# Kernel tuning notes

Measured on AMD Instinct MI355X. Metric: run time of the kernel, lower is better.

The kernel has to match this reference:

```python
import math
import jax
import jax.numpy as jnp
from jax import lax
import numpy as np

D_MODEL = 1024
BATCH = 16
SEQ = 2048
DEPTH = 2

CTX_LEN = 256
GRID_W = 64
N_BRANCHES = 4
BRANCH_WIDTH = 512
POOL_WIDTH = 512
POOL_GROUP = 128
POOL_WINDOWS = (2, 4, 8, 16)
SSD_HEADS = 8
SSD_HEADDIM = 64
SSD_INNER = SSD_HEADS * SSD_HEADDIM
SSD_GROUPS = 2
SSD_STATE = 64
SSD_XBC = SSD_INNER + 2 * SSD_GROUPS * SSD_STATE
SSD_CONV = 5
SSD_CHUNK = 128
DIFF_HEADS = 4
DIFF_DK = 64
DIFF_DV = 2 * DIFF_DK
DIFF_QK_WIDTH = DIFF_HEADS * 2 * DIFF_DK
DIFF_V_WIDTH = DIFF_HEADS * DIFF_DV
ATTN_BLOCK = 128
ROPE_BASE = 10000.0
SGU_WIDTH = 512
SGU_GROUPS = 4
SGU_GROUP_W = SGU_WIDTH // SGU_GROUPS
SGU_CHUNK = 128
N_EXPERTS = 16
EXPERT_FF = 512
EC_CAPACITY_FACTOR = 2
LN_EPS = 1e-5
ALPHA = (2 * DEPTH) ** 0.25
BETA = (8 * DEPTH) ** -0.25
PROJ_WIDTHS = (POOL_WIDTH, SSD_INNER, SSD_XBC, 2 * SSD_HEADS, DIFF_QK_WIDTH, DIFF_QK_WIDTH, DIFF_V_WIDTH, 2 * SGU_WIDTH)
IN_COLS = sum(PROJ_WIDTHS)


def layer_norm(x, g, b):
    xf = x.astype(jnp.float32)
    mu = jnp.mean(xf, axis=-1, keepdims=True)
    var = jnp.mean(jnp.square(xf - mu), axis=-1, keepdims=True)
    return ((xf - mu) * lax.rsqrt(var + LN_EPS) * g + b).astype(x.dtype)


def rms_norm(xf, g):
    return xf * lax.rsqrt(jnp.mean(jnp.square(xf), axis=-1, keepdims=True) + LN_EPS) * g


def modulate(x, shift, scale):
    return x * (1 + scale) + shift


def flip(t):
    return jnp.flip(t, axis=1)


def pool_mix(xp, pool_w, pool_scale):
    bsz, n, _ = xp.shape
    xf = xp.astype(jnp.float32)
    cs = jnp.concatenate([jnp.zeros((bsz, 1, POOL_WIDTH), jnp.float32), jnp.cumsum(xf, axis=1)], axis=1)
    t = jnp.arange(n)
    outs = []
    for g, w in enumerate(POOL_WINDOWS):
        lo = jnp.clip(t - w // 2, 0, n)
        hi = jnp.clip(t + w // 2, 0, n)
        csg = cs[:, :, g * POOL_GROUP:(g + 1) * POOL_GROUP]
        mean = (csg[:, hi] - csg[:, lo]) / (hi - lo).astype(jnp.float32)[None, :, None]
        outs.append(mean - xf[:, :, g * POOL_GROUP:(g + 1) * POOL_GROUP])
    pooled = jnp.stack(outs, axis=2).astype(xp.dtype)
    mixed = jnp.einsum('bngc,gcd->bngd', pooled, pool_w).reshape(bsz, n, POOL_WIDTH)
    return mixed * pool_scale


def depthwise_conv(x, w, b):
    ch = x.shape[-1]
    y = lax.conv_general_dilated(x, w[:, None, :].astype(x.dtype), window_strides=(1,),
                                 padding=[(SSD_CONV // 2, SSD_CONV // 2)],
                                 dimension_numbers=('NWC', 'WIO', 'NWC'), feature_group_count=ch)
    return y + b


def ssd_prep(xbc, dt_raw, conv_w, conv_b, dt_bias):
    bsz, n, _ = xbc.shape
    xbc = jax.nn.silu(depthwise_conv(xbc, conv_w, conv_b))
    xs, bm, cm = jnp.split(xbc, [SSD_INNER, SSD_INNER + SSD_GROUPS * SSD_STATE], axis=-1)
    dt = jax.nn.softplus(dt_raw.astype(jnp.float32).reshape(bsz, n, 2, SSD_HEADS) + dt_bias.astype(jnp.float32))
    return (xs.reshape(bsz, n, SSD_HEADS, SSD_HEADDIM),
            bm.reshape(bsz, n, SSD_GROUPS, SSD_STATE),
            cm.reshape(bsz, n, SSD_GROUPS, SSD_STATE),
            dt[:, :, 0], dt[:, :, 1])


def ssd_chunked(x, dt, a_neg, bmat, cmat, init_state, with_output):
    f32 = jnp.float32
    bsz, n, nh, hp = x.shape
    nc = n // SSD_CHUNK
    rep = nh // SSD_GROUPS
    xdt = (x.astype(f32) * dt[..., None]).reshape(bsz, nc, SSD_CHUNK, nh, hp)
    a_cs = jnp.cumsum((dt * a_neg).reshape(bsz, nc, SSD_CHUNK, nh).transpose(0, 3, 1, 2), axis=-1)
    bh = jnp.repeat(bmat.astype(f32), rep, axis=2).reshape(bsz, nc, SSD_CHUNK, nh, SSD_STATE)
    ch = jnp.repeat(cmat.astype(f32), rep, axis=2).reshape(bsz, nc, SSD_CHUNK, nh, SSD_STATE)
    decay_to_end = jnp.exp(a_cs[..., -1:] - a_cs)
    chunk_states = jnp.einsum('bclhn,bhcl,bclhp->bchpn', bh, decay_to_end, xdt)
    chunk_decay = jnp.exp(a_cs[..., -1])

    def carry_step(state, inp):
        s_k, d_k = inp
        return state * d_k[:, :, None, None] + s_k, state

    final, entering = lax.scan(carry_step, init_state,
                               (jnp.moveaxis(chunk_states, 1, 0), jnp.moveaxis(chunk_decay, 2, 0)))
    if not with_output:
        return None, final
    entering = jnp.moveaxis(entering, 0, 1)
    seg = a_cs[..., :, None] - a_cs[..., None, :]
    lower = jnp.tril(jnp.ones((SSD_CHUNK, SSD_CHUNK), dtype=bool))
    lmat = jnp.exp(jnp.where(lower, seg, -jnp.inf))
    scores = jnp.einsum('bclhn,bcshn->bhcls', ch, bh) * lmat
    y = (jnp.einsum('bhcls,bcshp->bclhp', scores, xdt)
         + jnp.einsum('bclhn,bchpn,bhcl->bclhp', ch, entering, jnp.exp(a_cs)))
    return y.reshape(bsz, n, nh, hp), final


def ssd_finish(y_f, y_b, xs, z, d_skip, g):
    bsz, n = z.shape[:2]
    y = y_f + y_b + d_skip.astype(jnp.float32)[:, None] * xs.astype(jnp.float32)
    y = y.reshape(bsz, n, SSD_INNER) * jax.nn.silu(z.astype(jnp.float32))
    return rms_norm(y, g.astype(jnp.float32)).astype(z.dtype)


def rotate(x, pos):
    half = x.shape[-1] // 2
    inv = ROPE_BASE ** (-jnp.arange(half, dtype=jnp.float32) / half)
    ang = pos.astype(jnp.float32)[:, None] * inv
    cos = jnp.cos(ang)[None, :, None, :]
    sin = jnp.sin(ang)[None, :, None, :]
    xf = x.astype(jnp.float32)
    x1, x2 = xf[..., :half], xf[..., half:]
    return jnp.concatenate([x1 * cos - x2 * sin, x1 * sin + x2 * cos], axis=-1).astype(x.dtype)


def axial_rope(x, rows, cols):
    half = x.shape[-1] // 2
    return jnp.concatenate([rotate(x[..., :half], rows), rotate(x[..., half:], cols)], axis=-1)


def diff_heads(q, rows, cols, use_rope):
    bsz, n, _ = q.shape
    q = q.reshape(bsz, n, DIFF_HEADS * 2, DIFF_DK)
    if use_rope:
        q = axial_rope(q, rows, cols)
    q = q.reshape(bsz, n, DIFF_HEADS, 2, DIFF_DK).transpose(0, 2, 3, 1, 4)
    return q[:, :, 0], q[:, :, 1]


def value_heads(v):
    bsz, n, _ = v.shape
    return v.reshape(bsz, n, DIFF_HEADS, DIFF_DV).transpose(0, 2, 1, 3)


def diff_attend(q1, q2, k1, k2, v, lam):
    scale = DIFF_DK ** -0.5
    s1 = jnp.einsum('bhqd,bhkd->bhqk', q1, k1).astype(jnp.float32) * scale
    s2 = jnp.einsum('bhqd,bhkd->bhqk', q2, k2).astype(jnp.float32) * scale
    a = jax.nn.softmax(s1, axis=-1) - lam * jax.nn.softmax(s2, axis=-1)
    return jnp.einsum('bhqk,bhkd->bhqd', a.astype(v.dtype), v)


def blocked_diff_attention(q1, q2, k1, k2, v, lam):
    bsz, nh, n, dk = q1.shape
    nb = n // ATTN_BLOCK

    def blocks(q):
        return q.reshape(bsz, nh, nb, ATTN_BLOCK, dk).transpose(2, 0, 1, 3, 4)

    out = lax.map(lambda qq: diff_attend(qq[0], qq[1], k1, k2, v, lam), (blocks(q1), blocks(q2)))
    return out.transpose(1, 2, 0, 3, 4).reshape(bsz, nh, n, DIFF_DV)


def diff_head_norm(o, g, lam_init):
    bsz, nh, n, dv = o.shape
    of = rms_norm(o.astype(jnp.float32), g.astype(jnp.float32)) * (1.0 - lam_init)
    return of.transpose(0, 2, 1, 3).reshape(bsz, n, nh * dv).astype(o.dtype)


def spatial_gating(uv, ln_g, ln_b, w_s, b_s):
    bsz, n, _ = uv.shape
    u, v = jnp.split(jax.nn.gelu(uv), 2, axis=-1)
    v = layer_norm(v, ln_g, ln_b)
    vg = v.reshape(bsz, n // SGU_CHUNK, SGU_CHUNK, SGU_GROUPS, SGU_GROUP_W)
    vm = jnp.einsum('gpq,bcqgd->bcpgd', w_s, vg) + b_s.T[None, None, :, :, None]
    return u * vm.reshape(bsz, n, SGU_WIDTH)


def merge_branches(h, branches, w_gate, w_branch, w_out):
    acc = jax.nn.sigmoid(h @ w_gate[0]) * (branches[0] @ w_branch[0])
    for k in range(1, N_BRANCHES):
        acc = acc + jax.nn.sigmoid(h @ w_gate[k]) * (branches[k] @ w_branch[k])
    return acc @ w_out


def token_mixer(h_lat, h_ctx, rows, cols, layer_idx, need_ctx, w_in, conv_w, conv_b, a_log, dt_bias,
                ssd_d, ssd_norm_g, diff_lambda, diff_norm_g, pool_w, pool_scale, sgu_ln_g, sgu_ln_b,
                sgu_w, sgu_b, w_gate, w_branch, w_out):
    offsets = np.cumsum(PROJ_WIDTHS)[:-1].tolist()
    pool_l, z_l, xbc_l, dt_l, q_l, k_l, v_l, uv_l = jnp.split(h_lat @ w_in, offsets, axis=-1)
    pool_c, z_c, xbc_c, dt_c, q_c, k_c, v_c, uv_c = jnp.split(h_ctx @ w_in, offsets, axis=-1)

    y_pool_l = pool_mix(pool_l, pool_w, pool_scale)

    a_neg = -jnp.exp(a_log.astype(jnp.float32))
    xs_c, bm_c, cm_c, dtf_c, dtb_c = ssd_prep(xbc_c, dt_c, conv_w, conv_b, dt_bias)
    zero = jnp.zeros((h_ctx.shape[0], SSD_HEADS, SSD_HEADDIM, SSD_STATE), jnp.float32)
    yf_c, sf_c = ssd_chunked(xs_c, dtf_c, a_neg[0], bm_c, cm_c, zero, need_ctx)
    yb_c, sb_c = ssd_chunked(flip(xs_c), flip(dtb_c), a_neg[1], flip(bm_c), flip(cm_c), zero, need_ctx)
    xs_l, bm_l, cm_l, dtf_l, dtb_l = ssd_prep(xbc_l, dt_l, conv_w, conv_b, dt_bias)
    yf_l, _ = ssd_chunked(xs_l, dtf_l, a_neg[0], bm_l, cm_l, sf_c, True)
    yb_l, _ = ssd_chunked(flip(xs_l), flip(dtb_l), a_neg[1], flip(bm_l), flip(cm_l), sb_c, True)
    y_ssd_l = ssd_finish(yf_l, flip(yb_l), xs_l, z_l, ssd_d, ssd_norm_g)

    lam_init = 0.8 - 0.6 * math.exp(-0.3 * layer_idx)
    dl = diff_lambda.astype(jnp.float32)
    lam = jnp.exp(jnp.sum(dl[0] * dl[1])) - jnp.exp(jnp.sum(dl[2] * dl[3])) + lam_init
    q1_l, q2_l = diff_heads(q_l, rows, cols, True)
    k1_l, k2_l = diff_heads(k_l, rows, cols, True)
    k1_c, k2_c = diff_heads(k_c, rows, cols, False)
    vh_l, vh_c = value_heads(v_l), value_heads(v_c)
    k1_all = jnp.concatenate([k1_l, k1_c], axis=2)
    k2_all = jnp.concatenate([k2_l, k2_c], axis=2)
    v_all = jnp.concatenate([vh_l, vh_c], axis=2)
    y_diff_l = diff_head_norm(blocked_diff_attention(q1_l, q2_l, k1_all, k2_all, v_all, lam), diff_norm_g, lam_init)

    y_sgu_l = spatial_gating(uv_l, sgu_ln_g, sgu_ln_b, sgu_w, sgu_b)

    y_lat = merge_branches(h_lat, (y_pool_l, y_ssd_l, y_diff_l, y_sgu_l), w_gate, w_branch, w_out)
# ... rest of the reference not shown
```

## Files before the change

### kernel.hip

```cpp
#include <hip/hip_runtime.h>
#include <hip/hip_cooperative_groups.h>
#include <cstdio>
#include <cstdint>
namespace cg = cooperative_groups;

typedef unsigned short u16;
using bf16x8 = __attribute__((ext_vector_type(8))) short;
using bf16x4 = __attribute__((ext_vector_type(4))) short;
using f32x4 = __attribute__((ext_vector_type(4))) float;
using u32x4 = __attribute__((ext_vector_type(4))) unsigned;

#define DI __device__ __forceinline__
#define MFMA16(a, b, c) __builtin_amdgcn_mfma_f32_16x16x32_bf16((a), (b), (c), 0, 0, 0)

constexpr int NB = 16, SEQ = 2048, CTXL = 256, SP = 2304, NTOK = NB * SP, DM = 1024;
constexpr int HROWS = 8 * SP;
constexpr int INC = 4368, INP = 4480;
constexpr int NFFN_LAT = 65536, NFFN_ALL = 73728;
constexpr float LN_EPS = 1e-5f;
constexpr float ALPHA = 1.41421356237309515f;
constexpr int SMEM_BYTES = 81920;
constexpr int NPHASE = 2 + 2 * (2 * 5 + 7);


// ... 63 lines not shown
DI float bf2f(u16 v) { return __uint_as_float(((unsigned)v) << 16); }
DI float bflo(unsigned p) { return __uint_as_float(p << 16); }
DI float bfhi(unsigned p) { return __uint_as_float(p & 0xffff0000u); }
DI float sigmoidf_(float x) { return __builtin_amdgcn_rcpf(1.f + __expf(-x)); }
DI float siluf_(float x) { return x * __builtin_amdgcn_rcpf(1.f + __expf(-x)); }
DI float geluf_(float x) { float y = 0.7978845608028654f * (x + 0.044715f * x * x * x); float t = 1.f - 2.f * __builtin_amdgcn_rcpf(__expf(2.f * y) + 1.f); return 0.5f * x * (1.f + t); }
DI float softplusf_(float x) { return x > 20.f ? x : log1pf(__expf(x)); }
DI bf16x4 pack4(float a, float b, float c, float d) { u32x2 r = {pack2(a, b), pack2(c, d)}; return __builtin_bit_cast(bf16x4, r); }
DI bf16x4 pack4v(f32x4 v) { return pack4(v[0], v[1], v[2], v[3]); }
DI float wave_sum(float v) { for (int o = 32; o > 0; o >>= 1) v += __shfl_xor(v, o); return v; }

template <int MI, int NI, bool SWAP, bool LOWREG = false>
DI void mma_lds(const u16* As, int lda, const u16* Bs, int ldb, int ksteps, f32x4 (&acc)[MI][NI], int fr, int fq) {
  for (int ks = 0; ks < ksteps; ++ks) {
    if (LOWREG) __builtin_amdgcn_sched_barrier(0);
    bf16x8 a[MI], b[NI];
#pragma unroll
    for (int m = 0; m < MI; ++m) a[m] = *(const bf16x8*)(As + (m * 16 + fr) * lda + ks * 32 + fq * 8);
#pragma unroll
    for (int n = 0; n < NI; ++n) b[n] = *(const bf16x8*)(Bs + (n * 16 + fr) * ldb + ks * 32 + fq * 8);
#pragma unroll
    for (int m = 0; m < MI; ++m)
#pragma unroll
      for (int n = 0; n < NI; ++n) acc[m][n] = SWAP ? MFMA16(b[n], a[m], acc[m][n]) : MFMA16(a[m], b[n], acc[m][n]);
  }
}

constexpr int LDT = 72;
template <int NI, bool SWAP, bool GATHER, bool PF2 = true>
DI void gemm_main(const u16* __restrict__ A, int lda, const int* __restrict__ aidx, int arow0, const u16* __restrict__ Bt, int ldb, int brow0,
                  int K, f32x4 (&acc)[4][NI], u16* smem) {
  constexpr int BN = NI * 32;
  constexpr int NBL = BN / 32;
  const int tid = TID(), wave = tid >> 6, lane = tid & 63, fr = lane & 15, fq = lane >> 4;
  const int wr = wave >> 1, wc = wave & 1;
  u16* As = smem;
  u16* Bs = smem + 2 * 128 * LDT;
  const int lr = tid >> 3, lc = (tid & 7) * 8;
  const u16* ap[4];
#pragma unroll
  for (int i = 0; i < 4; ++i) {
    int r = arow0 + lr + 32 * i;
    size_t rr = GATHER ? (size_t)aidx[r] : (size_t)r;
    ap[i] = A + rr * lda + lc;
  }
  const u16* bp = Bt + (size_t)(brow0 + lr) * ldb + lc;
  u32x4 ra0[4], rb0[NBL], ra1[4], rb1[NBL];
  const int nk = K / 64;
#define GLOAD(RA, RB, KO)                                                                   \
  {                                                                                         \
    _Pragma("unroll") for (int i = 0; i < 4; ++i) RA[i] = *(const u32x4*)(ap[i] + (KO));    \
    _Pragma("unroll") for (int i = 0; i < NBL; ++i) RB[i] = *(const u32x4*)(bp + (size_t)(32 * i) * ldb + (KO)); \
  }
#define SSTORE(RA, RB, BUF)                                                                 \
  {                                                                                         \
    _Pragma("unroll") for (int i = 0; i < 4; ++i) *(u32x4*)(As + (BUF) * 128 * LDT + (lr + 32 * i) * LDT + lc) = RA[i];  \
    _Pragma("unroll") for (int i = 0; i < NBL; ++i) *(u32x4*)(Bs + (BUF) * BN * LDT + (lr + 32 * i) * LDT + lc) = RB[i]; \
  }
#define COMPUTE(BUF) mma_lds<4, NI, SWAP, !PF2>(As + (BUF) * 128 * LDT + wr * 64 * LDT, LDT, Bs + (BUF) * BN * LDT + wc * (NI * 16) * LDT, LDT, 2, acc, fr, fq)
  if (PF2) {
    GLOAD(ra0, rb0, 0);
    GLOAD(ra1, rb1, 64);
    __syncthreads();
    SSTORE(ra0, rb0, 0);
    __syncthreads();
    for (int kt = 0; kt < nk; kt += 2) {
      if (kt + 2 < nk) GLOAD(ra0, rb0, (kt + 2) * 64);
      COMPUTE(0);
      SSTORE(ra1, rb1, 1);
      __syncthreads();
      if (kt + 3 < nk) GLOAD(ra1, rb1, (kt + 3) * 64);
      COMPUTE(1);
      if (kt + 2 < nk) SSTORE(ra0, rb0, 0);
      __syncthreads();
    }
  } else {
    GLOAD(ra0, rb0, 0);
    __syncthreads();
    SSTORE(ra0, rb0, 0);
    __syncthreads();
    for (int kt = 0; kt < nk; kt += 2) {
      GLOAD(ra0, rb0, (kt + 1) * 64);
      COMPUTE(0);
      SSTORE(ra0, rb0, 1);
      __syncthreads();
      if (kt + 2 < nk) GLOAD(ra0, rb0, (kt + 2) * 64);
      COMPUTE(1);
      if (kt + 2 < nk) SSTORE(ra0, rb0, 0);
      __syncthreads();
    }
  }
#undef GLOAD
#undef SSTORE
#undef COMPUTE
}

template <int NI> DI void zero_acc(f32x4 (&a)[4][NI]) {
#pragma unroll
  for (int m = 0; m < 4; ++m)
#pragma unroll
    for (int n = 0; n < NI; ++n) a[m][n] = f32x4{0.f, 0.f, 0.f, 0.f};
}

DI void cvt_tile(const float* __restrict__ src0, const float* __restrict__ src1, int ld, u16* __restrict__ dst, int K, int n0, int k0, int mode, u16* lds) {
  const int tid = TID();
  constexpr int LC = 66;
  __syncthreads();
  if (mode == 3) {
    for (int idx = tid; idx < 4096; idx += 256) {
      int n = idx >> 6, kk = idx & 63;
      lds[kk * LC + n] = f2bf(src0[(size_t)(n0 + n) * ld + k0 + kk]);
    }
  } else {
    for (int idx = tid; idx < 4096; idx += 256) {
      int kk = idx >> 6, n = idx & 63;
      int nn = n0 + n;
      float v = 0.f;
      if (mode == 0) v = src0[(size_t)(k0 + kk) * ld + nn];
      else if (mode == 1) {
        int col = nn < 1792 ? nn : (nn < 4352 ? nn + 16 : (nn < 4368 ? nn - 4352 + 1792 : -1));
        if (col >= 0) v = src0[(size_t)(k0 + kk) * ld + col];
        if (nn >= 1792 && nn < 2304) v *= 0.125f;
      } else {
        int g = nn >> 5, r = nn & 31;
        v = (r < 16) ? src0[(size_t)(k0 + kk) * ld + g * 16 + r] : src1[(size_t)(k0 + kk) * ld + g * 16 + r - 16];
      }
      lds[kk * LC + n] = f2bf(v);
    }
  }
  __syncthreads();
  for (int c = tid; c < 512; c += 256) {
    int n = c & 63, kc = (c >> 6) * 8;
    bf16x8 o;
#pragma unroll
    for (int j = 0; j < 8; ++j) o[j] = (short)lds[(kc + j) * LC + n];
    *(bf16x8*)(dst + (size_t)(n0 + n) * K + k0 + kc) = o;
  }
}

DI void mod_item(const Params& P, int item, char* smem) {
  const int l = item / 96, n0 = (item % 96) * 64;
  float* sc = (float*)smem;
  const int tid = TID();
  __syncthreads();
  for (int i = tid; i < 17 * 1024; i += 256) {
    int s = i >> 10, kk = i & 1023;
    float v = s < 16 ? P.c[s * 1024 + kk] : P.c_ctx[kk];
    sc[i] = siluf_(v);
  }
  __syncthreads();
  const int col = tid & 63, kp = tid >> 6;
  float a[17];
#pragma unroll
  for (int s = 0; s < 17; ++s) a[s] = 0.f;
  const float* w = P.w_mod + (size_t)l * 1024 * 6144 + n0 + col;
  for (int kk = kp * 256; kk < kp * 256 + 256; ++kk) {
    float wv = w[(size_t)kk * 6144];
#pragma unroll
    for (int s = 0; s < 17; ++s) a[s] += sc[s * 1024 + kk] * wv;
  }
  __syncthreads();
  float* red = (float*)smem;
#pragma unroll
  for (int s = 0; s < 17; ++s) red[(kp * 17 + s) * 64 + col] = a[s];
  __syncthreads();
  for (int i = tid; i < 17 * 64; i += 256) {
    int s = i >> 6, cc = i & 63;
    float v = red[(0 * 17 + s) * 64 + cc] + red[(1 * 17 + s) * 64 + cc] + red[(2 * 17 + s) * 64 + cc] + red[(3 * 17 + s) * 64 + cc];
    ((float*)(P.ws + OFF_mod))[((size_t)l * 17 + s) * 6144 + n0 + cc] = v + P.b_mod[l * 6144 + n0 + cc];
  }
}

DI void misc_item(const Params& P) {
  const int tid = TID();
  for (int i = tid; i < 1024; i += 256) {
    int pos = i >> 4, f = i & 15;
    float inv = powf(10000.f, -(float)f / 16.f);
    float ang = (float)pos * inv;
    ((float*)(P.ws + OFF_rope))[i * 2] = cosf(ang);
    ((float*)(P.ws + OFF_rope))[i * 2 + 1] = sinf(ang);
  }
  if (tid < 2) {
    const float* dl = P.diff_lambda + tid * 256;
    float s1 = 0.f, s2 = 0.f;
    for (int i = 0; i < 64; ++i) { s1 += dl[i] * dl[64 + i]; s2 += dl[128 + i] * dl[192 + i]; }
    float lam_init = 0.8f - 0.6f * expf(-0.3f * (float)tid);
    ((float*)(P.ws + OFF_lamv))[tid * 2] = expf(s1) - expf(s2) + lam_init;
    ((float*)(P.ws + OFF_lamv))[tid * 2 + 1] = lam_init;
  }
}

DI void phase_prologue(const Params& P, char* smem) {
  const int per_layer = 1120 + 4 * 256 + 4 * 128 + 256 + 16 + 16;
  const int ncvt = 2 * per_layer;
  const int total = ncvt + 192 + 1;
  for (int it = blockIdx.x; it < total; it += gridDim.x) {
    if (it < ncvt) {
      const int l = it / per_layer;
      int t = it % per_layer;
      const float* s0; u16* dst; int ld, K, ntk, mode;
      if (t < 1120) { s0 = P.w_in + (size_t)l * 1024 * INC; ld = INC; dst = ((u16*)(P.ws + OFF_WinT)) + (size_t)l * INP * 1024; K = 1024; ntk = 16; mode = 1; }
      else if (t < 2144) { t -= 1120; int kq = t >> 8; t &= 255; s0 = P.w_gate + ((size_t)l * 4 + kq) * 1024 * 1024; ld = 1024; dst = ((u16*)(P.ws + OFF_WgT)) + ((size_t)l * 4 + kq) * 1024 * 1024; K = 1024; ntk = 16; mode = 0; }
      else if (t < 2656) { t -= 2144; int kq = t >> 7; t &= 127; s0 = P.w_branch + ((size_t)l * 4 + kq) * 512 * 1024; ld = 1024; dst = ((u16*)(P.ws + OFF_WbT)) + ((size_t)l * 4 + kq) * 1024 * 512; K = 512; ntk = 8; mode = 0; }
      else if (t < 2912) { t -= 2656; s0 = P.w_out + (size_t)l * 1024 * 1024; ld = 1024; dst = ((u16*)(P.ws + OFF_WoT)) + (size_t)l * 1024 * 1024; K = 1024; ntk = 16; mode = 0; }
      else if (t < 2928) { t -= 2912; int g = t >> 2; t &= 3; s0 = P.pool_w + ((size_t)l * 4 + g) * 128 * 128; ld = 128; dst = ((u16*)(P.ws + OFF_poolT)) + ((size_t)l * 4 + g) * 128 * 128; K = 128; ntk = 2; mode = 0; }
      else { t -= 2928; int g = t >> 2; t &= 3; s0 = P.sgu_w + ((size_t)l * 4 + g) * 128 * 128; ld = 128; dst = ((u16*)(P.ws + OFF_sguW)) + ((size_t)l * 4 + g) * 128 * 128; K = 128; ntk = 2; mode = 3; }
      const int tn = t / ntk, tk = t % ntk;
      cvt_tile(s0, s0, ld, dst, K, tn * 64, tk * 64, mode, (u16*)smem);
    } else if (it < ncvt + 192) {
      mod_item(P, it - ncvt, smem);
    } else {
      misc_item(P);
    }
  }
}

DI void ffn_cvt_item(const Params& P, int l, int it, char* smem) {
  const int e = it / 384;
  int t = it % 384;
  if (t < 256) {
    cvt_tile(P.w1 + ((size_t)l * 16 + e) * 1024 * 512, P.w3 + ((size_t)l * 16 + e) * 1024 * 512, 512, ((u16*)(P.ws + OFF_W13T)) + (size_t)e * 1024 * 1024, 1024, (t >> 4) * 64, (t & 15) * 64, 2, (u16*)smem);
  } else {
    t -= 256;
    const float* s = P.w2 + ((size_t)l * 16 + e) * 512 * 1024;
    cvt_tile(s, s, 1024, ((u16*)(P.ws + OFF_W2T)) + (size_t)e * 1024 * 512, 512, (t >> 3) * 64, (t & 7) * 64, 0, (u16*)smem);
  }
}

DI void load_row_f32(const float* p, int lane, float (&v)[16]) {
#pragma unroll
  for (int k = 0; k < 4; ++k) { float4 t = *(const float4*)(p + lane * 4 + 256 * k); v[4 * k] = t.x; v[4 * k + 1] = t.y; v[4 * k + 2] = t.z; v[4 * k + 3] = t.w; }
}
DI void load_row_bf16(const u16* p, int lane, float (&v)[16]) {
#pragma unroll
  for (int k = 0; k < 4; ++k) { bf16x4 t = *(const bf16x4*)(p + lane * 4 + 256 * k); for (int i = 0; i < 4; ++i) v[4 * k + i] = bf2f((u16)t[i]); }
}
DI void store_row_f32(float* p, int lane, const float (&v)[16]) {
#pragma unroll
  for (int k = 0; k < 4; ++k) *(float4*)(p + lane * 4 + 256 * k) = make_float4(v[4 * k], v[4 * k + 1], v[4 * k + 2], v[4 * k + 3]);
}
DI void store_row_bf16(u16* p, int lane, const float (&v)[16]) {
#pragma unroll
  for (int k = 0; k < 4; ++k) *(bf16x4*)(p + lane * 4 + 256 * k) = pack4(v[4 * k], v[4 * k + 1], v[4 * k + 2], v[4 * k + 3]);
}
DI void ln_row(float (&v)[16], const float* g, const float* b, int lane) {
  float s = 0.f;
#pragma unroll
  for (int i = 0; i < 16; ++i) s += v[i];
  float mu = wave_sum(s) * (1.f / 1024.f);
// ... 334 lines not shown
  u16* As = (u16*)smem;
  u16* Bs = As + 128 * LDK;
  const int jp = mt % 18, bl = mt / 18;
  const bool lat = jp < 16;
  const int n = lat ? SEQ : CTXL;
  const int p0 = lat ? jp * 128 : (jp - 16) * 128;
  const int seqbase = bl * SP + (lat ? 0 : SEQ);
  const int half = 1 << g;
  __syncthreads();
  {
    const int cch = tid & 15;
    const u16* src = ((u16*)(P.ws + OFF_xp)) + (size_t)seqbase * 512 + g * 128 + cch * 8;
    for (int ii = 0; ii < 8; ++ii) {
      int i = (tid >> 4) + 16 * ii;
      int p = p0 + i;
      int lo = max(p - half, 0), hi = min(p + half, n);
      float s[8];
#pragma unroll
      for (int e = 0; e < 8; ++e) s[e] = 0.f;
      for (int r = lo; r < hi; ++r) {
        bf16x8 t = *(const bf16x8*)(src + (size_t)r * 512);
#pragma unroll
        for (int e = 0; e < 8; ++e) s[e] += bf2f((u16)t[e]);
      }
      bf16x8 self = *(const bf16x8*)(src + (size_t)p * 512);
      float inv = 1.f / (float)(hi - lo);
      bf16x8 o;
#pragma unroll
      for (int e = 0; e < 8; ++e) o[e] = (short)f2bf(s[e] * inv - bf2f((u16)self[e]));
      *(bf16x8*)(As + i * LDK + cch * 8) = o;
    }
    const u16* wsrc = ((u16*)(P.ws + OFF_poolT)) + ((size_t)l * 4 + g) * 128 * 128;
    for (int cid = tid; cid < 2048; cid += 256) {
      int r = cid >> 4, c8 = (cid & 15) * 8;
      *(u32x4*)(Bs + r * LDK + c8) = *(const u32x4*)(wsrc + r * 128 + c8);
    }
  }
  __syncthreads();
  f32x4 acc[4][4];
  zero_acc<4>(acc);
  mma_lds<4, 4, true>(As + wr * 64 * LDK, LDK, Bs + wc * 64 * LDK, LDK, 4, acc, fr, fq);
  const float* psc = P.pool_scale + l * 512 + g * 128;
#pragma unroll
  for (int m = 0; m < 4; ++m)
#pragma unroll
    for (int nn = 0; nn < 4; ++nn) {
      int r = wr * 64 + m * 16 + fr, c = wc * 64 + nn * 16 + fq * 4;
      float4 sc = *(const float4*)(psc + c);
      f32x4 v = acc[m][nn];
      *(bf16x4*)(((u16*)(P.ws + OFF_br0)) + (size_t)(hb * HROWS + mt * 128 + r) * 512 + g * 128 + c) = pack4(v[0] * sc.x, v[1] * sc.y, v[2] * sc.z, v[3] * sc.w);
    }
}

DI void sgu_item(const Params& P, int l, int hb, int mt, char* smem) {
  const int tid = TID(), wave = tid >> 6, lane = tid & 63, fr = lane & 15, fq = lane >> 4;
  const int wr = wave >> 1, wc = wave & 1;
  u16* As = (u16*)smem;
  u16* Bs = As + 128 * LDK;
  float* st = (float*)(Bs + 128 * LDK);
  const u16* gv = ((u16*)(P.ws + OFF_gvT)) + (size_t)mt * 512 * 128;
  __syncthreads();
  {
    int i = tid & 127, part = tid >> 7;
    float s = 0.f;
#pragma unroll 16
    for (int c = part * 256; c < part * 256 + 256; ++c) s += bf2f(gv[c * 128 + i]);
    st[part * 128 + i] = s;
    __syncthreads();
    float mu = (st[i] + st[128 + i]) * (1.f / 512.f);
    __syncthreads();
    float qv = 0.f;
#pragma unroll 16
    for (int c = part * 256; c < part * 256 + 256; ++c) { float d = bf2f(gv[c * 128 + i]) - mu; qv += d * d; }
    st[part * 128 + i] = qv;
    __syncthreads();
    float var = (st[i] + st[128 + i]) * (1.f / 512.f);
    __syncthreads();
    if (part == 0) { st[256 + i] = mu; st[384 + i] = rsqrtf(var + LN_EPS); }
  }
  const float* mu = st + 256;
  const float* rs = st + 384;
  for (int g = 0; g < 4; ++g) {
    __syncthreads();
    const u16* wsrc = ((u16*)(P.ws + OFF_sguW)) + ((size_t)l * 4 + g) * 128 * 128;
    for (int cid = tid; cid < 2048; cid += 256) {
      int r = cid >> 4, c8 = (cid & 15) * 8;
      *(u32x4*)(As + r * LDK + c8) = *(const u32x4*)(wsrc + r * 128 + c8);
      bf16x8 t = *(const bf16x8*)(gv + (size_t)(g * 128 + r) * 128 + c8);
      float lg = P.sgu_ln_g[l * 512 + g * 128 + r], lb = P.sgu_ln_b[l * 512 + g * 128 + r];
      bf16x8 o;
#pragma unroll
      for (int e = 0; e < 8; ++e) o[e] = (short)f2bf((bf2f((u16)t[e]) - mu[c8 + e]) * rs[c8 + e] * lg + lb);
      *(bf16x8*)(Bs + r * LDK + c8) = o;
    }
    __syncthreads();
    f32x4 acc[4][4];
    zero_acc<4>(acc);
    mma_lds<4, 4, true>(As + wr * 64 * LDK, LDK, Bs + wc * 64 * LDK, LDK, 4, acc, fr, fq);
    const float* bs = P.sgu_b + ((size_t)l * 4 + g) * 128;
#pragma unroll
    for (int m = 0; m < 4; ++m) {
      int pp = wr * 64 + m * 16 + fr;
      float bias = bs[pp];
#pragma unroll
      for (int nn = 0; nn < 4; ++nn) {
        int d = wc * 64 + nn * 16 + fq * 4;
        u16* up = ((u16*)(P.ws + OFF_br3)) + (size_t)(hb * HROWS + mt * 128 + pp) * 512 + g * 128 + d;
        bf16x4 uu = *(const bf16x4*)up;
        f32x4 v = acc[m][nn];
        *(bf16x4*)up = pack4((v[0] + bias) * bf2f((u16)uu[0]), (v[1] + bias) * bf2f((u16)uu[1]), (v[2] + bias) * bf2f((u16)uu[2]), (v[3] + bias) * bf2f((u16)uu[3]));
      }
    }
  }
}

DI void attn_item(const Params& P, int l, int hb, int item, char* smem) {
  const int tid = TID(), wave = tid >> 6, lane = tid & 63, fr = lane & 15, fq = lane >> 4;
  const int qt = item % 18, h = (item / 18) & 3, bl = item / 72;
  const bool ctxq = qt >= 16;
  const int key0 = ctxq ? SEQ : 0, nkt = ctxq ? 4 : 36;
  const int hrow_q0 = bl * SP + qt * 128 + wave * 32;
  constexpr int KT = 64 * LDT, VT = 128 * LDT;
  u16* Ks = (u16*)smem;
  u16* Vs = Ks + 2 * KT;
  constexpr float LOG2E = 1.4426950408889634f;
  for (int sub = 0; sub < 2; ++sub) {
    const int hs = 2 * h + sub;
    bf16x8 qf[2][2];
#pragma unroll
    for (int qb = 0; qb < 2; ++qb)
#pragma unroll
      for (int ks = 0; ks < 2; ++ks) qf[qb][ks] = *(const bf16x8*)(((u16*)(P.ws + OFF_q)) + (size_t)(hrow_q0 + qb * 16 + fr) * 512 + hs * 64 + ks * 32 + fq * 8);
    f32x4 ot[8][2];
#pragma unroll
    for (int d = 0; d < 8; ++d) { ot[d][0] = f32x4{0.f, 0.f, 0.f, 0.f}; ot[d][1] = f32x4{0.f, 0.f, 0.f, 0.f}; }
    float mrow[2] = {-INFINITY, -INFINITY}, lrow[2] = {0.f, 0.f};
    const u16* Kg = ((u16*)(P.ws + OFF_k)) + ((size_t)bl * SP + key0) * 512 + hs * 64;
    const u16* Vg = ((u16*)(P.ws + OFF_vT)) + ((size_t)bl * 512 + h * 128) * SP + key0;
    u32x4 rk[2], rv[4];
    const u16* kgp = Kg + (size_t)(tid >> 2) * 512 + (tid & 3) * 16;
    const u16* vgp = Vg + (size_t)(tid >> 1) * SP + (tid & 1) * 32;
    u16* ksp = Ks + (tid >> 2) * LDT + (tid & 3) * 16;
    u16* vsp = Vs + (tid >> 1) * LDT + (tid & 1) * 32;
    auto gloadK = [&](int t) {
      const u16* kp = kgp + (size_t)t * 64 * 512;
      rk[0] = *(const u32x4*)(kp); rk[1] = *(const u32x4*)(kp + 8);
    };
    auto gloadV = [&](int t) {
      const u16* vp = vgp + t * 64;
      rv[0] = *(const u32x4*)(vp); rv[1] = *(const u32x4*)(vp + 8); rv[2] = *(const u32x4*)(vp + 16); rv[3] = *(const u32x4*)(vp + 24);
    };
    auto sstore = [&](int buf) {
      u16* kp = ksp + buf * KT;
      *(u32x4*)(kp) = rk[0]; *(u32x4*)(kp + 8) = rk[1];
      u16* vp = vsp + buf * VT;
      *(u32x4*)(vp) = rv[0]; *(u32x4*)(vp + 8) = rv[1]; *(u32x4*)(vp + 16) = rv[2]; *(u32x4*)(vp + 24) = rv[3];
    };
    gloadK(0); gloadV(0);
    __syncthreads();
    sstore(0);
    __syncthreads();
    for (int t = 0; t < nkt; ++t) {
      const int cur = t & 1;
      if (t + 1 < nkt) gloadK(t + 1);
      const u16* Kc = Ks + cur * KT;
      const u16* Vc = Vs + cur * VT;
      f32x4 st[4][2];
#pragma unroll
      for (int k4 = 0; k4 < 4; ++k4) { st[k4][0] = f32x4{0.f, 0.f, 0.f, 0.f}; st[k4][1] = f32x4{0.f, 0.f, 0.f, 0.f}; }
#pragma unroll
      for (int k4 = 0; k4 < 4; ++k4)
// ... 463 lines not shown
  const int wr = wave >> 1, wc = wave & 1;
  const int nmt = last ? 512 : 576;
  for (;;) {
    const int it = wq_next(wq_ctr(P, ph), smem);
    if (it >= nmt * 8) break;
    int mt = it / 8, nt = it % 8;
    int R0 = mt * 128;
    int e = R0 < NFFN_LAT ? (R0 >> 8) & 15 : (R0 - NFFN_LAT) >> 9;
    f32x4 acc[4][4];
    zero_acc<4>(acc);
    gemm_main<4, true, true>(((u16*)(P.ws + OFF_H)), DM, ((int*)(P.ws + OFF_tokidx)), R0, ((u16*)(P.ws + OFF_W13T)) + (size_t)e * 1024 * 1024, 1024, nt * 128, 1024, acc, (u16*)smem);
#pragma unroll
    for (int m = 0; m < 4; ++m)
#pragma unroll
      for (int n2 = 0; n2 < 2; ++n2) {
        int r = R0 + wr * 64 + m * 16 + fr;
        int hc = (nt * 4 + wc * 2 + n2) * 16 + fq * 4;
        f32x4 a = acc[m][2 * n2], b = acc[m][2 * n2 + 1];
        *(bf16x4*)(((u16*)(P.ws + OFF_hid)) + (size_t)r * 512 + hc) = pack4(siluf_(a[0]) * b[0], siluf_(a[1]) * b[1], siluf_(a[2]) * b[2], siluf_(a[3]) * b[3]);
      }
  }
}

DI void phase_ffn2(const Params& P, int l, char* smem, int ph) {
  const bool last = (l == 1);
  const int tid = TID(), wave = tid >> 6, lane = tid & 63, fr = lane & 15, fq = lane >> 4;
  const int wr = wave >> 1, wc = wave & 1;
  const int nmt = last ? 512 : 576;
  for (;;) {
    const int it = wq_next(wq_ctr(P, ph), smem);
    if (it >= nmt * 8) break;
    int mt = it / 8, nt = it % 8;
    int R0 = mt * 128;
    int e = R0 < NFFN_LAT ? (R0 >> 8) & 15 : (R0 - NFFN_LAT) >> 9;
    f32x4 acc[4][4];
    zero_acc<4>(acc);
    gemm_main<4, true, false>(((u16*)(P.ws + OFF_hid)), 512, nullptr, R0, ((u16*)(P.ws + OFF_W2T)) + (size_t)e * 1024 * 512, 512, nt * 128, 512, acc, (u16*)smem);
#pragma unroll
    for (int m = 0; m < 4; ++m) {
      int r = R0 + wr * 64 + m * 16 + fr;
      float gt = ((float*)(P.ws + OFF_gatev))[r];
#pragma unroll
      for (int n = 0; n < 4; ++n) {
        int c = nt * 128 + wc * 64 + n * 16 + fq * 4;
        f32x4 v = acc[m][n];
        *(bf16x4*)(((u16*)(P.ws + OFF_ye)) + (size_t)r * DM + c) = pack4(v[0] * gt, v[1] * gt, v[2] * gt, v[3] * gt);
      }
    }
  }
}

DI void phase_mix2(const Params& P, int l, int hb, char* smem, int ph) {
  const bool last = (l == 1);
  const int nA = 576, nG = 144, nS = 1152, nP = 576;
  for (;;) {
    const int it = wq_next(wq_ctr(P, ph), smem);
    if (it >= nA + nG + nS + nP) break;
    if (it < nA) {
      if (last && (it % 18) >= 16) continue;
      attn_item(P, l, hb, it, smem);
    } else if (it < nA + nG) {
      const int mt = it - nA;
      if (last && (mt % 18) >= 16) continue;
      sgu_item(P, l, hb, mt, smem);
    } else if (it < nA + nG + nS) {
      ssd_state_item(P, l, hb, it - nA - nG, smem);
    } else {
      const int t = it - nA - nG - nS;
      const int mt = t >> 2, g = t & 3;
      if (last && (mt % 18) >= 16) continue;
      pool_item(P, l, hb, mt, g, smem);
    }
  }
}

DI void phase_ssd_out(const Params& P, int l, int hb, char* smem, int ph) {
  const bool last = (l == 1);
  for (;;) {
    const int it = wq_next(wq_ctr(P, ph), smem);
    if (it >= 8 * 18 * 8) break;
    int jp = (it >> 3) % 18;
    if (last && jp >= 16) continue;
    ssd_out_item(P, l, hb, it, smem);
  }
}

#define XB_TMO      128
#define XB_XCNT(j)  (256  + 64 * (j))
#define XB_XSUB(j)  (1280 + 64 * (j))
#define XB_XGEN(j)  (2304 + 64 * (j))
#define XB_TOP      3328
#define XB_TOPGEN   3392
#define XCD_BAR_WORDS 3456
#define XB_SPIN_CAP (1u << 18)
#define LAS __attribute__((address_space(3)))

__device__ __forceinline__ unsigned xb_ld(unsigned* p)              { return __hip_atomic_load(p, __ATOMIC_RELAXED, __HIP_MEMORY_SCOPE_AGENT); }
__device__ __forceinline__ unsigned xb_add(unsigned* p, unsigned v) { return __hip_atomic_fetch_add(p, v, __ATOMIC_RELAXED, __HIP_MEMORY_SCOPE_AGENT); }
__device__ __forceinline__ unsigned xb_xcc_id() { return (unsigned)__builtin_amdgcn_s_getreg((3 << 11) | 20) & 0xFu; }
#define XB_SPIN(cond, bar) do { unsigned _sp = 0; while (cond) { __builtin_amdgcn_s_sleep(1); \
    if ((++_sp & 255u) == 0u) { if (xb_ld(&(bar)[XB_TMO])) break; if (_sp > XB_SPIN_CAP) { atomicAdd(&(bar)[XB_TMO], 1u); break; } } } } while (0)

struct XcdBarrier {
    unsigned* bar; unsigned x;
    volatile LAS unsigned* st;
};

__device__ __forceinline__ XcdBarrier xcd_barrier_post(unsigned* bar, volatile LAS unsigned* st) {
    XcdBarrier b; b.bar = bar; b.x = xb_xcc_id(); b.st = st;
    if (threadIdx.x == 0) (void)xb_add(&bar[XB_XCNT(b.x)], 1u);
    return b;
}
__device__ __forceinline__ void xcd_barrier_complete(unsigned* bar, unsigned x, unsigned& nloc, unsigned& nx) {
    const unsigned G = gridDim.x * gridDim.y * gridDim.z;
    unsigned sum, cnt, mine, sp = 0u;
    for (;;) {
        sum = 0u; cnt = 0u; mine = 0u;
// ... 51 lines not shown
  {                                                         \
    if (ph >= ph_begin && ph < ph_end) { code; }            \
    ++ph;                                                   \
    if (COOP && ph > ph_begin && ph < ph_end) {             \
      if (ph == 1) cg::this_grid().sync();                  \
      else xcd_barrier(xb);                                 \
    }                                                       \
  }
  PHASE(phase_prologue(P, smem));
  PHASE(phase_h0(P));
#pragma unroll 1
  for (int l = 0; l < 2; ++l) {
#pragma unroll 1
    for (int hb = 0; hb < 2; ++hb) {
      PHASE(phase_proj(P, l, hb, smem, ph));
      PHASE(phase_ssd_prep(P, l, hb, smem, ph));
      PHASE(phase_mix2(P, l, hb, smem, ph));
      PHASE(phase_carry(P));
      PHASE(phase_ssd_out(P, l, hb, smem, ph));
    }
    PHASE(phase_merge(P, l, smem, ph));
    PHASE(phase_outproj(P, l, smem, ph));
    PHASE(phase_ln1(P, l, smem));
    PHASE(phase_topk(P, l, smem));
    PHASE(phase_ffn1(P, l, smem, ph));
    PHASE(phase_ffn2(P, l, smem, ph));
    PHASE(phase_ln2(P, l));
  }
#undef PHASE
}

#ifndef MK_COOP
#define MK_COOP 1
#endif

extern "C" void kernel_launch(void* const* d_in, const int* in_sizes, int n_in, void* d_out, int out_size, void* d_ws, size_t ws_size,
                              hipStream_t stream) {
  Params p{};
  const float* const* in = (const float* const*)d_in;
  p.x = in[0]; p.c = in[1]; p.ctx = in[2]; p.c_ctx = in[3]; p.w_mod = in[4]; p.b_mod = in[5]; p.w_in = in[6]; p.conv_w = in[7];
  p.conv_b = in[8]; p.a_log = in[9]; p.dt_bias = in[10]; p.ssd_d = in[11]; p.ssd_norm_g = in[12]; p.diff_lambda = in[13];
  p.diff_norm_g = in[14]; p.pool_w = in[15]; p.pool_scale = in[16]; p.sgu_ln_g = in[17]; p.sgu_ln_b = in[18]; p.sgu_w = in[19];
  p.sgu_b = in[20]; p.w_gate = in[21]; p.w_branch = in[22]; p.w_out = in[23]; p.ln1_g = in[24]; p.ln1_b = in[25]; p.w_router = in[26];
  p.w1 = in[27]; p.w3 = in[28]; p.w2 = in[29]; p.ln2_g = in[30]; p.ln2_b = in[31];
  p.out = (float*)d_out;
  p.ws = (char*)d_ws;
  if (WS_NEED > ws_size) { fprintf(stderr, "workspace too small: need %zu have %zu\n", (size_t)WS_NEED, ws_size); return; }

  static int grid_blocks = 0;
  if (!grid_blocks) {
    int dev = 0, cus = 0, per_cu = 0;
    hipGetDevice(&dev);
    hipDeviceGetAttribute(&cus, hipDeviceAttributeMultiprocessorCount, dev);
    if (MK_COOP) hipOccupancyMaxActiveBlocksPerMultiprocessor(&per_cu, mk_forward<true>, 256, 0);
    else hipOccupancyMaxActiveBlocksPerMultiprocessor(&per_cu, mk_forward<false>, 256, 0);
    if (per_cu < 1) per_cu = 1;
    if (per_cu > 2) per_cu = 2;
    grid_blocks = cus * per_cu;
  }
#if MK_COOP
  hipMemsetAsync((char*)d_ws + OFF_bar, 0, 32768, stream);
  int b = 0, e = NPHASE;
  void* args[] = {&p, &b, &e};
  hipError_t err = hipLaunchCooperativeKernel((void*)mk_forward<true>, dim3(grid_blocks), dim3(256), args, 0, stream);
  if (err != hipSuccess) fprintf(stderr, "cooperative launch failed: %s (grid %d)\n", hipGetErrorString(err), grid_blocks);
#else
  for (int ph = 0; ph < NPHASE; ++ph) hipLaunchKernelGGL(mk_forward<false>, dim3(grid_blocks), dim3(256), 0, stream, p, ph, ph + 1);
#endif
}
```

Measured before the change: 6.842 ms.

## Interleave GEMM LDS stores with MMA, split SGU work, reorder work queues

Splits each GEMM k-tile compute into two half-steps and places the A and B shared-memory stores between them, so LDS writes overlap with MFMA work. Batches global loads in the weight conversion and modulation loops to raise memory-level parallelism. Rewrites the SGU layer-norm statistics as a single vectorised pass and splits SGU items per group. Puts SGU items first in the mixing queue, orders attention items so the context-query tiles come last, and runs the small modulation items at the start of the prologue. The single-pass variance (E[x²]−mu²) is less numerically stable, and the extra register arrays may raise register pressure.

```diff
diff --git a/kernel.hip b/kernel.hip
--- a/kernel.hip
+++ b/kernel.hip
@@ -139,12 +139,11 @@
     _Pragma("unroll") for (int i = 0; i < 4; ++i) RA[i] = *(const u32x4*)(ap[i] + (KO));    \
     _Pragma("unroll") for (int i = 0; i < NBL; ++i) RB[i] = *(const u32x4*)(bp + (size_t)(32 * i) * ldb + (KO)); \
   }
-#define SSTORE(RA, RB, BUF)                                                                 \
-  {                                                                                         \
-    _Pragma("unroll") for (int i = 0; i < 4; ++i) *(u32x4*)(As + (BUF) * 128 * LDT + (lr + 32 * i) * LDT + lc) = RA[i];  \
-    _Pragma("unroll") for (int i = 0; i < NBL; ++i) *(u32x4*)(Bs + (BUF) * BN * LDT + (lr + 32 * i) * LDT + lc) = RB[i]; \
-  }
+#define SSTORE_A(RA, BUF) { _Pragma("unroll") for (int i = 0; i < 4; ++i) *(u32x4*)(As + (BUF) * 128 * LDT + (lr + 32 * i) * LDT + lc) = RA[i]; }
+#define SSTORE_B(RB, BUF) { _Pragma("unroll") for (int i = 0; i < NBL; ++i) *(u32x4*)(Bs + (BUF) * BN * LDT + (lr + 32 * i) * LDT + lc) = RB[i]; }
+#define SSTORE(RA, RB, BUF) { SSTORE_A(RA, BUF) SSTORE_B(RB, BUF) }
 #define COMPUTE(BUF) mma_lds<4, NI, SWAP, !PF2>(As + (BUF) * 128 * LDT + wr * 64 * LDT, LDT, Bs + (BUF) * BN * LDT + wc * (NI * 16) * LDT, LDT, 2, acc, fr, fq)
+#define COMPUTE_KS(BUF, KS) mma_lds<4, NI, SWAP, false>(As + (BUF) * 128 * LDT + wr * 64 * LDT + (KS) * 32, LDT, Bs + (BUF) * BN * LDT + wc * (NI * 16) * LDT + (KS) * 32, LDT, 1, acc, fr, fq)
   if (PF2) {
     GLOAD(ra0, rb0, 0);
     GLOAD(ra1, rb1, 64);
@@ -153,12 +152,16 @@
     __syncthreads();
     for (int kt = 0; kt < nk; kt += 2) {
       if (kt + 2 < nk) GLOAD(ra0, rb0, (kt + 2) * 64);
-      COMPUTE(0);
-      SSTORE(ra1, rb1, 1);
+      COMPUTE_KS(0, 0);
+      SSTORE_A(ra1, 1);
+      COMPUTE_KS(0, 1);
+      SSTORE_B(rb1, 1);
       __syncthreads();
       if (kt + 3 < nk) GLOAD(ra1, rb1, (kt + 3) * 64);
-      COMPUTE(1);
-      if (kt + 2 < nk) SSTORE(ra0, rb0, 0);
+      COMPUTE_KS(1, 0);
+      if (kt + 2 < nk) SSTORE_A(ra0, 0);
+      COMPUTE_KS(1, 1);
+      if (kt + 2 < nk) SSTORE_B(rb0, 0);
       __syncthreads();
     }
   } else {
@@ -180,6 +183,9 @@
 #undef GLOAD
 #undef SSTORE
 #undef COMPUTE
+#undef COMPUTE_KS
+#undef SSTORE_A
+#undef SSTORE_B
 }
 
 template <int NI> DI void zero_acc(f32x4 (&a)[4][NI]) {
@@ -193,27 +199,32 @@
   const int tid = TID();
   constexpr int LC = 66;
   __syncthreads();
+  float v[16];
   if (mode == 3) {
-    for (int idx = tid; idx < 4096; idx += 256) {
-      int n = idx >> 6, kk = idx & 63;
-      lds[kk * LC + n] = f2bf(src0[(size_t)(n0 + n) * ld + k0 + kk]);
-    }
+#pragma unroll
+    for (int i = 0; i < 16; ++i) { int idx = tid + 256 * i; int n = idx >> 6, kk = idx & 63; v[i] = src0[(size_t)(n0 + n) * ld + k0 + kk]; }
+#pragma unroll
+    for (int i = 0; i < 16; ++i) { int idx = tid + 256 * i; int n = idx >> 6, kk = idx & 63; lds[kk * LC + n] = f2bf(v[i]); }
   } else {
-    for (int idx = tid; idx < 4096; idx += 256) {
+#pragma unroll
+    for (int i = 0; i < 16; ++i) {
+      int idx = tid + 256 * i;
       int kk = idx >> 6, n = idx & 63;
       int nn = n0 + n;
-      float v = 0.f;
-      if (mode == 0) v = src0[(size_t)(k0 + kk) * ld + nn];
+      float t = 0.f;
+      if (mode == 0) t = src0[(size_t)(k0 + kk) * ld + nn];
       else if (mode == 1) {
         int col = nn < 1792 ? nn : (nn < 4352 ? nn + 16 : (nn < 4368 ? nn - 4352 + 1792 : -1));
-        if (col >= 0) v = src0[(size_t)(k0 + kk) * ld + col];
-        if (nn >= 1792 && nn < 2304) v *= 0.125f;
+        if (col >= 0) t = src0[(size_t)(k0 + kk) * ld + col];
+        if (nn >= 1792 && nn < 2304) t *= 0.125f;
       } else {
         int g = nn >> 5, r = nn & 31;
-        v = (r < 16) ? src0[(size_t)(k0 + kk) * ld + g * 16 + r] : src1[(size_t)(k0 + kk) * ld + g * 16 + r - 16];
-      }
-      lds[kk * LC + n] = f2bf(v);
-    }
+        t = (r < 16) ? src0[(size_t)(k0 + kk) * ld + g * 16 + r] : src1[(size_t)(k0 + kk) * ld + g * 16 + r - 16];
+      }
+      v[i] = t;
+    }
+#pragma unroll
+    for (int i = 0; i < 16; ++i) { int idx = tid + 256 * i; int kk = idx >> 6, n = idx & 63; lds[kk * LC + n] = f2bf(v[i]); }
   }
   __syncthreads();
   for (int c = tid; c < 512; c += 256) {
@@ -241,10 +252,14 @@
 #pragma unroll
   for (int s = 0; s < 17; ++s) a[s] = 0.f;
   const float* w = P.w_mod + (size_t)l * 1024 * 6144 + n0 + col;
-  for (int kk = kp * 256; kk < kp * 256 + 256; ++kk) {
-    float wv = w[(size_t)kk * 6144];
-#pragma unroll
-    for (int s = 0; s < 17; ++s) a[s] += sc[s * 1024 + kk] * wv;
+  for (int k0 = kp * 256; k0 < kp * 256 + 256; k0 += 16) {
+    float wv[16];
+#pragma unroll
+    for (int u = 0; u < 16; ++u) wv[u] = w[(size_t)(k0 + u) * 6144];
+#pragma unroll
+    for (int u = 0; u < 16; ++u)
+#pragma unroll
+      for (int s = 0; s < 17; ++s) a[s] += sc[s * 1024 + k0 + u] * wv[u];
   }
   __syncthreads();
   float* red = (float*)smem;
@@ -281,7 +296,8 @@
   const int per_layer = 1120 + 4 * 256 + 4 * 128 + 256 + 16 + 16;
   const int ncvt = 2 * per_layer;
   const int total = ncvt + 192 + 1;
-  for (int it = blockIdx.x; it < total; it += gridDim.x) {
+  for (int it0 = blockIdx.x; it0 < total; it0 += gridDim.x) {
+    const int it = it0 < 193 ? ncvt + it0 : it0 - 193;
     if (it < ncvt) {
       const int l = it / per_layer;
       int t = it % per_layer;
@@ -722,7 +738,7 @@
     }
 }
 
-DI void sgu_item(const Params& P, int l, int hb, int mt, char* smem) {
+DI void sgu_item(const Params& P, int l, int hb, int mt, int g, char* smem) {
   const int tid = TID(), wave = tid >> 6, lane = tid & 63, fr = lane & 15, fq = lane >> 4;
   const int wr = wave >> 1, wc = wave & 1;
   u16* As = (u16*)smem;
@@ -731,26 +747,36 @@
   const u16* gv = ((u16*)(P.ws + OFF_gvT)) + (size_t)mt * 512 * 128;
   __syncthreads();
   {
-    int i = tid & 127, part = tid >> 7;
-    float s = 0.f;
-#pragma unroll 16
-    for (int c = part * 256; c < part * 256 + 256; ++c) s += bf2f(gv[c * 128 + i]);
-    st[part * 128 + i] = s;
-    __syncthreads();
-    float mu = (st[i] + st[128 + i]) * (1.f / 512.f);
-    __syncthreads();
-    float qv = 0.f;
-#pragma unroll 16
-    for (int c = part * 256; c < part * 256 + 256; ++c) { float d = bf2f(gv[c * 128 + i]) - mu; qv += d * d; }
-    st[part * 128 + i] = qv;
-    __syncthreads();
-    float var = (st[i] + st[128 + i]) * (1.f / 512.f);
-    __syncthreads();
-    if (part == 0) { st[256 + i] = mu; st[384 + i] = rsqrtf(var + LN_EPS); }
+    float* ps = (float*)smem;
+    float* pq = ps + 16 * 128;
+    const int cg = tid >> 4, tc = tid & 15;
+    float s8[8], q8[8];
+#pragma unroll
+    for (int e2 = 0; e2 < 8; ++e2) { s8[e2] = 0.f; q8[e2] = 0.f; }
+#pragma unroll 8
+    for (int c = 0; c < 32; ++c) {
+      u32x4 t = *(const u32x4*)(gv + (size_t)(cg * 32 + c) * 128 + tc * 8);
+#pragma unroll
+      for (int e2 = 0; e2 < 4; ++e2) {
+        float a = bflo(t[e2]), b = bfhi(t[e2]);
+        s8[2 * e2] += a; q8[2 * e2] += a * a; s8[2 * e2 + 1] += b; q8[2 * e2 + 1] += b * b;
+      }
+    }
+#pragma unroll
+    for (int e2 = 0; e2 < 8; ++e2) { ps[cg * 128 + tc * 8 + e2] = s8[e2]; pq[cg * 128 + tc * 8 + e2] = q8[e2]; }
+    __syncthreads();
+    if (tid < 128) {
+      float s = 0.f, q = 0.f;
+#pragma unroll
+      for (int g2 = 0; g2 < 16; ++g2) { s += ps[g2 * 128 + tid]; q += pq[g2 * 128 + tid]; }
+      const float mu_ = s * (1.f / 512.f);
+      const float var = fmaxf(q * (1.f / 512.f) - mu_ * mu_, 0.f);
+      st[256 + tid] = mu_; st[384 + tid] = rsqrtf(var + LN_EPS);
+    }
   }
   const float* mu = st + 256;
   const float* rs = st + 384;
-  for (int g = 0; g < 4; ++g) {
+  {
     __syncthreads();
     const u16* wsrc = ((u16*)(P.ws + OFF_sguW)) + ((size_t)l * 4 + g) * 128 * 128;
     for (int cid = tid; cid < 2048; cid += 256) {
@@ -786,7 +812,9 @@
 
 DI void attn_item(const Params& P, int l, int hb, int item, char* smem) {
   const int tid = TID(), wave = tid >> 6, lane = tid & 63, fr = lane & 15, fq = lane >> 4;
-  const int qt = item % 18, h = (item / 18) & 3, bl = item / 72;
+  int qt, h, bl;
+  if (item < 512) { bl = item >> 6; h = (item >> 4) & 3; qt = item & 15; }
+  else { const int j = item - 512; bl = j >> 3; h = (j >> 1) & 3; qt = 16 + (j & 1); }
   const bool ctxq = qt >= 16;
   const int key0 = ctxq ? SEQ : 0, nkt = ctxq ? 4 : 36;
   const int hrow_q0 = bl * SP + qt * 128 + wave * 32;
@@ -1356,17 +1384,18 @@
 
 DI void phase_mix2(const Params& P, int l, int hb, char* smem, int ph) {
   const bool last = (l == 1);
-  const int nA = 576, nG = 144, nS = 1152, nP = 576;
+  const int nG = 576, nA = 576, nS = 1152, nP = 576;
   for (;;) {
     const int it = wq_next(wq_ctr(P, ph), smem);
     if (it >= nA + nG + nS + nP) break;
-    if (it < nA) {
-      if (last && (it % 18) >= 16) continue;
-      attn_item(P, l, hb, it, smem);
-    } else if (it < nA + nG) {
-      const int mt = it - nA;
+    if (it < nG) {
+      const int mt = it >> 2, g = it & 3;
       if (last && (mt % 18) >= 16) continue;
-      sgu_item(P, l, hb, mt, smem);
+      sgu_item(P, l, hb, mt, g, smem);
+    } else if (it < nG + nA) {
+      const int ia = it - nG;
+      if (last && ia >= 512) continue;
+      attn_item(P, l, hb, ia, smem);
     } else if (it < nA + nG + nS) {
       ssd_state_item(P, l, hb, it - nA - nG, smem);
     } else {
@@ -1524,8 +1553,7 @@
     int dev = 0, cus = 0, per_cu = 0;
     hipGetDevice(&dev);
     hipDeviceGetAttribute(&cus, hipDeviceAttributeMultiprocessorCount, dev);
-    if (MK_COOP) hipOccupancyMaxActiveBlocksPerMultiprocessor(&per_cu, mk_forward<true>, 256, 0);
-    else hipOccupancyMaxActiveBlocksPerMultiprocessor(&per_cu, mk_forward<false>, 256, 0);
+    (void)hipOccupancyMaxActiveBlocksPerMultiprocessor(&per_cu, mk_forward<(MK_COOP != 0)>, 256, 0);
     if (per_cu < 1) per_cu = 1;
     if (per_cu > 2) per_cu = 2;
     grid_blocks = cus * per_cu;
```

New measurement: 6.322 ms. 1.08x faster.
